# Kernel tuning notes

Hardware: AMD Instinct MI355X
Metric: run time of the kernel (lower is better)

## Reference

```python
import math
import jax, jax.numpy as jnp
from jax import lax

D_MODEL = 1024
BATCH = 2
SEQ = 8192
DEPTH = 1
DEC_BATCH = 32
DEC_SEQ = 4
PAST_LEN = 8192
PAGE_SIZE = 128

FOX_HEADS = 8
FOX_HEAD_DIM = 64
FOX_WIDTH = FOX_HEADS * FOX_HEAD_DIM
FORGET_BIAS_CENTER = 3.0
Q_BLOCK = 128
GDN_HEADS = 4
GDN_KEY_DIM = 128
GDN_VAL_DIM = 128
GDN_QK_WIDTH = GDN_HEADS * GDN_KEY_DIM
GDN_V_WIDTH = GDN_HEADS * GDN_VAL_DIM
GDN_CONV_WIDTH = 4
GDN_CONV_CH = 2 * GDN_QK_WIDTH + GDN_V_WIDTH
GDN_CHUNK = 64
D_FF = 4 * D_MODEL
PLE_DIM = 256
NORM_EPS = 1e-6
IN_SPLITS = (FOX_WIDTH, FOX_WIDTH, FOX_WIDTH, FOX_HEADS, GDN_CONV_CH, GDN_HEADS, GDN_HEADS, GDN_V_WIDTH, 2 * D_MODEL)
D_IN = 3 * FOX_WIDTH + FOX_HEADS + GDN_CONV_CH + 2 * GDN_HEADS + GDN_V_WIDTH + 2 * D_MODEL


def rmsnorm(x, g):
    xf = x.astype(jnp.float32)
    y = xf * lax.rsqrt(jnp.mean(xf * xf, axis=-1, keepdims=True) + NORM_EPS)
    return (y * g.astype(jnp.float32)).astype(x.dtype)


def l2norm(x):
    xf = x.astype(jnp.float32)
    return xf * lax.rsqrt(jnp.sum(xf * xf, axis=-1, keepdims=True) + NORM_EPS)


def split_columns(proj):
    outs = []
    start = 0
    for width in IN_SPLITS:
        outs.append(proj[..., start:start + width])
        start += width
    return outs


def fox_prompt_attend(q, k, v, logf):
    b, seq_len, h, dh = q.shape
    n_blocks = seq_len // Q_BLOCK
    cum = jnp.cumsum(logf, axis=1).transpose(0, 2, 1)
    q_blocks = jnp.moveaxis(q.reshape(b, n_blocks, Q_BLOCK, h, dh), 1, 0)
    cum_blocks = jnp.moveaxis(cum.reshape(b, h, n_blocks, Q_BLOCK), 2, 0)
    key_pos = jnp.arange(seq_len)
    scale = dh ** -0.5

    def one_block(args):
        blk, q_i, cum_i = args
        s = jnp.einsum('bqhd,bkhd->bhqk', q_i, k).astype(jnp.float32) * scale
        s = s + cum_i[..., :, None] - cum[:, :, None, :]
        q_pos = blk * Q_BLOCK + jnp.arange(Q_BLOCK)
        s = jnp.where(q_pos[:, None] >= key_pos[None, :], s, -jnp.inf)
        p = jax.nn.softmax(s, axis=-1).astype(v.dtype)
        return jnp.einsum('bhqk,bkhd->bqhd', p, v)

    out = lax.map(one_block, (jnp.arange(n_blocks), q_blocks, cum_blocks))
    return jnp.moveaxis(out, 0, 1).reshape(b, seq_len, h, dh)


def fox_sample_attend(q, k, v, logf, k_pool, v_pool, logf_pool, page_table):
    b, s_new, h, dh = q.shape
    n_pages = page_table.shape[1]
    past = n_pages * k_pool.shape[1]
    k_past = k_pool[page_table].reshape(b, past, h, dh)
    v_past = v_pool[page_table].reshape(b, past, h, dh)
    lf_past = logf_pool[page_table].reshape(b, past, h)
    k_all = jnp.concatenate([k_past.astype(k.dtype), k], axis=1)
    v_all = jnp.concatenate([v_past.astype(v.dtype), v], axis=1)
    cum = jnp.cumsum(jnp.concatenate([lf_past.astype(jnp.float32), logf], axis=1), axis=1).transpose(0, 2, 1)
    s = jnp.einsum('bqhd,bkhd->bhqk', q, k_all).astype(jnp.float32) * (dh ** -0.5)
    s = s + cum[:, :, past:, None] - cum[:, :, None, :]
    q_pos = past + jnp.arange(s_new)
    key_pos = jnp.arange(past + s_new)
    s = jnp.where(q_pos[:, None] >= key_pos[None, :], s, -jnp.inf)
    p = jax.nn.softmax(s, axis=-1).astype(v.dtype)
    return jnp.einsum('bhqk,bkhd->bqhd', p, v_all)


def causal_short_conv(x, buf, w):
    seq_len = x.shape[1]
    xp = jnp.concatenate([buf.astype(x.dtype), x], axis=1)
    y = w[0] * xp[:, 0:seq_len]
    for i in range(1, GDN_CONV_WIDTH):
        y = y + w[i] * xp[:, i:i + seq_len]
    return jax.nn.silu(y), xp[:, seq_len:]


def gated_delta_chunked(q, k, v, g, beta, s0):
    b, seq_len, h, dk = q.shape
    dv = v.shape[-1]
    c = math.gcd(seq_len, GDN_CHUNK)
    n = seq_len // c

    def to_chunks(a):
        a = a.reshape((b, n, c, h) + a.shape[3:])
        return jnp.moveaxis(a, 3, 1)

    qc, kc, vc, gc, bc = (to_chunks(a) for a in (q, k, v, g, beta))
    cum = jnp.cumsum(gc, axis=-1)
    idx = jnp.arange(c)
    causal = idx[:, None] >= idx[None, :]
    strict = idx[:, None] > idx[None, :]
    decay = jnp.exp(jnp.where(causal, cum[..., :, None] - cum[..., None, :], -jnp.inf))
    k_beta = kc * bc[..., None]
    amat = jnp.where(strict, jnp.einsum('bhnid,bhnjd->bhnij', k_beta, kc) * decay, 0.0)
    eye = jnp.eye(c, dtype=amat.dtype)
    tmat = lax.linalg.triangular_solve(amat + eye, jnp.broadcast_to(eye, amat.shape), left_side=True, lower=True)
    u = tmat @ (vc * bc[..., None])
    w = tmat @ (k_beta * jnp.exp(cum)[..., None])
    qk = jnp.einsum('bhnid,bhnjd->bhnij', qc, kc) * decay
    q_dec = qc * jnp.exp(cum)[..., None]
    k_dec = kc * jnp.exp(cum[..., -1:] - cum)[..., None]
    chunk_decay = jnp.exp(cum[..., -1])

    def step(state, xs):
        u_n, w_n, qk_n, q_n, k_n, d_n = xs
        v_new = u_n - w_n @ state
        o_n = q_n @ state + qk_n @ v_new
        state = state * d_n[..., None, None] + jnp.einsum('bhck,bhcv->bhkv', k_n, v_new)
        return state, o_n

    xs = tuple(jnp.moveaxis(a, 2, 0) for a in (u, w, qk, q_dec, k_dec, chunk_decay))
    s_final, o = lax.scan(step, s0, xs)
    o = jnp.moveaxis(jnp.moveaxis(o, 0, 2), 1, 3).reshape(b, seq_len, h, dv)
    return o, s_final


def hybrid_layer(x, ple, lw, attend_fn, conv_buf, ssm_state):
    b, seq_len, _ = x.shape
    f32 = jnp.float32
    xn = rmsnorm(x, lw['norm_mix_g'])
    proj = xn @ lw['w_in']
    fq, fk, fv, ff, gqkv, ga, gb, gz, gates = split_columns(proj)
    fq = rmsnorm(fq.reshape(b, seq_len, FOX_HEADS, FOX_HEAD_DIM), lw['fox_q_norm_g'])
    fk = rmsnorm(fk.reshape(b, seq_len, FOX_HEADS, FOX_HEAD_DIM), lw['fox_k_norm_g'])
    fv = fv.reshape(b, seq_len, FOX_HEADS, FOX_HEAD_DIM)
    logf = jax.nn.log_sigmoid((ff + lw['fox_f_bias']).astype(f32))
    o_a = attend_fn(fq, fk, fv, logf).reshape(b, seq_len, FOX_WIDTH)
    conv_out, conv_new = causal_short_conv(gqkv, conv_buf, lw['gdn_conv_w'])
    gq = conv_out[..., :GDN_QK_WIDTH].reshape(b, seq_len, GDN_HEADS, GDN_KEY_DIM)
    gk = conv_out[..., GDN_QK_WIDTH:2 * GDN_QK_WIDTH].reshape(b, seq_len, GDN_HEADS, GDN_KEY_DIM)
    gv = conv_out[..., 2 * GDN_QK_WIDTH:].reshape(b, seq_len, GDN_HEADS, GDN_VAL_DIM).astype(f32)
    gq = l2norm(gq) * (GDN_KEY_DIM ** -0.5)
    gk = l2norm(gk)
    log_decay = -jnp.exp(lw['gdn_a_log'].astype(f32)) * jax.nn.softplus(ga.astype(f32) + lw['gdn_dt_bias'].astype(f32))
    beta = jax.nn.sigmoid(gb.astype(f32))
    o_b, ssm_new = gated_delta_chunked(gq, gk, gv, log_decay, beta, ssm_state.astype(f32))
    o_b = rmsnorm(o_b, lw['gdn_out_norm_g']) * jax.nn.silu(gz.reshape(b, seq_len, GDN_HEADS, GDN_VAL_DIM).astype(f32))
    o_b = o_b.reshape(b, seq_len, GDN_V_WIDTH).astype(x.dtype)
    gate_a, gate_b = jnp.split(jax.nn.sigmoid(gates), 2, axis=-1)
    merged = gate_a * (o_a @ lw['w_branch_a']) + gate_b * (o_b @ lw['w_branch_b'])
    x = x + merged @ lw['w_out']
    h = rmsnorm(x, lw['norm_mlp_g'])
    x = x + jnp.square(jax.nn.relu(h @ lw['w_up'])) @ lw['w_down']
    ple_gate = jax.nn.sigmoid(rmsnorm(x, lw['norm_ple_g']) @ lw['w_ple_gate'])
    x = x + ple_gate * (ple @ lw['w_ple'])
    return x, (fk, fv, logf, conv_new, ssm_new)


def setup_inputs(seed: int = 0) -> dict:
    key = jax.random.key(seed)
    ks = jax.random.split(key, 32)
    f32 = jnp.float32
    n_pages = PAST_LEN // PAGE_SIZE
    n_used = DEC_BATCH * n_pages
    n_pool = n_used + (n_used + 3) // 4

    def nrm(k, shape, scale):
        return jax.random.normal(k, shape, f32) * scale

    dt = jnp.exp(jax.random.uniform(ks[16], (DEPTH, GDN_HEADS), f32, math.log(1e-3), math.log(1e-1)))
    return {
        'x_prompt': nrm(ks[0], (BATCH, SEQ, D_MODEL), 1.0),
        'x_sample': nrm(ks[1], (DEC_BATCH, DEC_SEQ, D_MODEL), 1.0),
        'p_prompt': nrm(ks[2], (DEPTH, BATCH, SEQ, PLE_DIM), 1.0),
        'p_sample': nrm(ks[3], (DEPTH, DEC_BATCH, DEC_SEQ, PLE_DIM), 1.0),
        'cache_k': nrm(ks[4], (DEPTH, n_pool, PAGE_SIZE, FOX_HEADS, FOX_HEAD_DIM), 1.0),
        'cache_v': nrm(ks[5], (DEPTH, n_pool, PAGE_SIZE, FOX_HEADS, FOX_HEAD_DIM), 1.0),
        'cache_logf': jax.nn.log_sigmoid(FORGET_BIAS_CENTER + nrm(ks[6], (DEPTH, n_pool, PAGE_SIZE, FOX_HEADS), 1.0)),
        'state_conv': nrm(ks[7], (DEPTH, DEC_BATCH, GDN_CONV_WIDTH - 1, GDN_CONV_CH), 1.0),
        'state_ssm': nrm(ks[8], (DEPTH, DEC_BATCH, GDN_HEADS, GDN_KEY_DIM, GDN_VAL_DIM), 0.3),
        'page_table': jax.random.permutation(ks[9], n_pool)[:n_used].reshape(DEC_BATCH, n_pages).astype(jnp.int32),
        'norm_mix_g': 1.0 + nrm(ks[10], (DEPTH, D_MODEL), 0.02),
        'w_in': nrm(ks[11], (DEPTH, D_MODEL, D_IN), D_MODEL ** -0.5),
        'fox_f_bias': FORGET_BIAS_CENTER + nrm(ks[12], (DEPTH, FOX_HEADS), 0.5),
        'fox_q_norm_g': 1.0 + nrm(ks[13], (DEPTH, FOX_HEAD_DIM), 0.02),
        'fox_k_norm_g': 1.0 + nrm(ks[14], (DEPTH, FOX_HEAD_DIM), 0.02),
        'gdn_conv_w': nrm(ks[15], (DEPTH, GDN_CONV_WIDTH, GDN_CONV_CH), GDN_CONV_WIDTH ** -0.5),
        'gdn_a_log': jnp.log(jax.random.uniform(ks[17], (DEPTH, GDN_HEADS), f32, 1.0, 16.0)),
        'gdn_dt_bias': dt + jnp.log(-jnp.expm1(-dt)),
        'gdn_out_norm_g': 1.0 + nrm(ks[18], (DEPTH, GDN_VAL_DIM), 0.02),
        'w_branch_a': nrm(ks[19], (DEPTH, FOX_WIDTH, D_MODEL), FOX_WIDTH ** -0.5),
        'w_branch_b': nrm(ks[20], (DEPTH, GDN_V_WIDTH, D_MODEL), GDN_V_WIDTH ** -0.5),
        'w_out': nrm(ks[21], (DEPTH, D_MODEL, D_MODEL), D_MODEL ** -0.5),
        'norm_mlp_g': 1.0 + nrm(ks[22], (DEPTH, D_MODEL), 0.02),
        'w_up': nrm(ks[23], (DEPTH, D_MODEL, D_FF), D_MODEL ** -0.5),
        'w_down': nrm(ks[24], (DEPTH, D_FF, D_MODEL), D_FF ** -0.5),
        'norm_ple_g': 1.0 + nrm(ks[25], (DEPTH, D_MODEL), 0.02),
        'w_ple_gate': nrm(ks[26], (DEPTH, D_MODEL, D_MODEL), D_MODEL ** -0.5),
        'w_ple': nrm(ks[27], (DEPTH, PLE_DIM, D_MODEL), PLE_DIM ** -0.5),
    }


def reference(x_prompt, x_sample, p_prompt, p_sample, cache_k, cache_v, cache_logf, state_conv, state_ssm, page_table,
              norm_mix_g, w_in, fox_f_bias, fox_q_norm_g, fox_k_norm_g, gdn_conv_w, gdn_a_log, gdn_dt_bias,
              gdn_out_norm_g, w_branch_a, w_branch_b, w_out, norm_mlp_g, w_up, w_down, norm_ple_g, w_ple_gate, w_ple):
    y_prompt = x_prompt
    y_sample = x_sample
# ... rest of the reference not shown
```

## Files before the change

### kernel.hip

```cpp
#include <hip/hip_runtime.h>
#include <cstdio>
#include <cstdint>
#include <cmath>

constexpr int D = 1024, SEQ = 8192, NB = 2, MP = NB * SEQ;
constexpr int DB = 32, DS = 4, MS = DB * DS;
constexpr int MT = MP + MS, MPAD = 16640;
constexpr int FH = 8, FD = 64, FW = 512;
constexpr int GH = 4, GK = 128, GV = 128, CCH = 1536, CW = 4;
constexpr int DFF = 4096, PLE = 256, DIN = 5648;
constexpr int PAST = 8192, PAGE = 128, NPAGES = 64;
constexpr int NIN = 5888;
constexpr float EPS = 1e-6f;
constexpr float C2 = 0.125f * 1.4426950408889634f;
constexpr float LOG2E = 1.4426950408889634f;

constexpr size_t OFF_YP = 0, OFF_YS = 16777216, OFF_KP = 16908288, OFF_VP = 25296896, OFF_LFP = 33685504, OFF_CVP = 33816576,
                 OFF_SSP = 33825792, OFF_KS = 33956864, OFF_VS = 34022400, OFF_LFS = 34087936, OFF_CVS = 34088960, OFF_SSS = 34236416, OUT_TOTAL = 36333568;

constexpr size_t MiB = 1u << 20;
constexpr size_t WS_CTL = 0, CTL_ZERO_BYTES = 1 * MiB;
constexpr size_t WS_WIN = 2 * MiB, WS_WAB = 14 * MiB, WS_WOUT = 16 * MiB, WS_WUP = 18 * MiB, WS_WDN = 26 * MiB, WS_WGT = 34 * MiB, WS_WPL = 36 * MiB;
constexpr size_t WS_XN = 40 * MiB, WS_QB = 74 * MiB, WS_KB = 91 * MiB, WS_VB = 108 * MiB, WS_GQ = 126 * MiB, WS_GZ = 176 * MiB, WS_GT = 194 * MiB;
constexpr size_t WS_GAB = 260 * MiB, WS_LGF = 261 * MiB, WS_CUM = 262 * MiB, WS_OAB = 264 * MiB, WS_MRG = 298 * MiB, WS_X1 = 332 * MiB, WS_X1B = 398 * MiB;
// ... 556 lines not shown
        if (r < I_B) { const int kb = r / 32, nb = r % 32; p0_transpose_item(F.in[20], D, WAB, D, 512, 64 * kb, 32 * nb, 32 * nb, nullptr, scr, F.lane); continue; } r -= I_B;
        if (r < I_O) { const int kb = r / 32, nb = r % 32; p0_transpose_item(F.in[21], D, WOUT, D, 0, 64 * kb, 32 * nb, 32 * nb, nullptr, scr, F.lane); continue; } r -= I_O;
        if (r < I_UP) { const int kb = r / 128, nb = r % 128; p0_transpose_item(F.in[23], DFF, WUP, D, 0, 64 * kb, 32 * nb, 32 * nb, F.in[22], scr, F.lane); continue; } r -= I_UP;
        if (r < I_DN) { const int kb = r / 32, nb = r % 32; p0_transpose_item(F.in[24], D, WDN, DFF, 0, 64 * kb, 32 * nb, 32 * nb, nullptr, scr, F.lane); continue; } r -= I_DN;
        if (r < I_G) { const int kb = r / 32, nb = r % 32; p0_transpose_item(F.in[26], D, WGT, D, 0, 64 * kb, 32 * nb, 32 * nb, F.in[25], scr, F.lane); continue; } r -= I_G;
        { const int kb = r / 32, nb = r % 32; p0_transpose_item(F.in[27], D, WPL, PLE, 0, 64 * kb, 32 * nb, 32 * nb, nullptr, scr, F.lane); }
    }
    { const int gt = F.vcu * (NWAVES * 64) + F.tid;
      if (gt < 16 * D) { const int r = gt / D, k = gt % D; const int col = r < 8 ? 1536 + r : (r < 12 ? 3080 + (r - 8) : 3084 + (r - 12));
          WIN[(size_t)(5632 + r) * D + k] = (bf16)f2bf(F.in[11][(size_t)k * DIN + col]); } }
    { bf16* XN = (bf16*)(F.ws + WS_XN); const GAS f32x4* gr = (const GAS f32x4*)F.in[10] + F.lane; f32x4 g[4];
#pragma unroll
      for (int j = 0; j < 4; ++j) g[j] = gr[64 * j];
      for (int m0 = gw; m0 < MT; m0 += 2 * NGW) {
          const int m1 = m0 + NGW; const bool two = m1 < MT;
          const float* x0 = m0 < MP ? F.in[0] + (size_t)m0 * D : F.in[1] + (size_t)(m0 - MP) * D;
          const float* x1 = !two ? x0 : (m1 < MP ? F.in[0] + (size_t)m1 * D : F.in[1] + (size_t)(m1 - MP) * D);
          const GAS f32x4* r0 = (const GAS f32x4*)x0 + F.lane; const GAS f32x4* r1 = (const GAS f32x4*)x1 + F.lane; f32x4 v0[4], v1[4]; float s0 = 0.f, s1 = 0.f;
#pragma unroll
          for (int j = 0; j < 4; ++j) { v0[j] = r0[64 * j]; v1[j] = r1[64 * j]; }
#pragma unroll
          for (int j = 0; j < 4; ++j) { s0 += (v0[j].x * v0[j].x + v0[j].y * v0[j].y) + (v0[j].z * v0[j].z + v0[j].w * v0[j].w); s1 += (v1[j].x * v1[j].x + v1[j].y * v1[j].y) + (v1[j].z * v1[j].z + v1[j].w * v1[j].w); }
          const float rs0 = __builtin_amdgcn_rsqf(wave_sum(s0) * (1.f / D) + EPS), rs1 = __builtin_amdgcn_rsqf(wave_sum(s1) * (1.f / D) + EPS);
          GAS unsigned long long* o0 = (GAS unsigned long long*)(XN + (size_t)m0 * D) + F.lane;
#pragma unroll
          for (int j = 0; j < 4; ++j) { const f32x4 y = v0[j] * rs0 * g[j]; o0[64 * j] = (unsigned long long)pk2(y.x, y.y) | ((unsigned long long)pk2(y.z, y.w) << 32); }
          if (two) { GAS unsigned long long* o1 = (GAS unsigned long long*)(XN + (size_t)m1 * D) + F.lane;
#pragma unroll
              for (int j = 0; j < 4; ++j) { const f32x4 y = v1[j] * rs1 * g[j]; o1[64 * j] = (unsigned long long)pk2(y.x, y.y) | ((unsigned long long)pk2(y.z, y.w) << 32); } }
      } }
    { bf16* PLB = (bf16*)(F.ws + WS_PLB);
      for (int m0 = gw; m0 < MT; m0 += 4 * NGW) { f32x4 v[4];
#pragma unroll
          for (int k = 0; k < 4; ++k) { const int m = m0 + k * NGW; if (m < MT) { const float* pr = m < MP ? F.in[2] + (size_t)m * PLE : F.in[3] + (size_t)(m - MP) * PLE; v[k] = *((const GAS f32x4*)pr + F.lane); } }
#pragma unroll
          for (int k = 0; k < 4; ++k) { const int m = m0 + k * NGW; if (m < MT) *((GAS unsigned long long*)(PLB + (size_t)m * PLE) + F.lane) = (unsigned long long)pk2(v[k].x, v[k].y) | ((unsigned long long)pk2(v[k].z, v[k].w) << 32); } } }
    { float* PT = (float*)(F.ws + WS_SFX);
      for (int u = gw; u < DB * NPAGES; u += NGW) { const int page = F.page_table[u]; const f32x4* src = (const f32x4*)(F.in[6] + (size_t)page * PAGE * FH) + F.lane * 4;
          const f32x4 a = src[0], b2 = src[1], c = src[2], d = src[3];
          f32x4 lo = a + c, hi = b2 + d;
#pragma unroll
          for (int o = 1; o < 64; o <<= 1) {
#pragma unroll
              for (int i = 0; i < 4; ++i) { lo[i] += __shfl_xor(lo[i], o); hi[i] += __shfl_xor(hi[i], o); } }
          if (F.lane == 0) { *(f32x4*)(PT + (size_t)u * FH) = lo; *(f32x4*)(PT + (size_t)u * FH + 4) = hi; } } }
}

constexpr float DC_T2 = 48.f;
constexpr int DP_STRIDE = 68;
#define DPPF(v, ctrl) __builtin_bit_cast(float, __builtin_amdgcn_update_dpp(0, __builtin_bit_cast(int, (v)), (ctrl), 0xf, 0xf, true))
__device__ __forceinline__ float red16(float v) { v += DPPF(v, 0xB1); v += DPPF(v, 0x4E); v += DPPF(v, 0x141); v += DPPF(v, 0x140); return v; }
__device__ __forceinline__ int wave_fetch(Frame& F, int qi, int lane) { unsigned v = 0; if (lane == 0) v = __hip_atomic_fetch_add((unsigned*)(F.ctl + CW_Q + 64 * qi), 1u, __ATOMIC_RELAXED, __HIP_MEMORY_SCOPE_AGENT); return (int)__builtin_amdgcn_readfirstlane(v); }
constexpr int DEC_XL_OFF = 110592, DEC_XL_WAVE = 640;
__device__ __forceinline__ void decode_unit(Frame& F, int unit, int h) {
    int tid_o = threadIdx.x; asm volatile("" : "+v"(tid_o));
    const int s = unit >> 6, pg = unit & 63, wv = __builtin_amdgcn_readfirstlane(tid_o >> 6), lane = tid_o & 63, dc = lane & 15, sub = lane >> 4;
    const bf16* QB = (const bf16*)(F.ws + WS_QB); const bf16* KB = (const bf16*)(F.ws + WS_KB); const float* LGF = (const float*)(F.ws + WS_LGF);
    const float* PT = (const float*)(F.ws + WS_SFX);
    const int page = F.page_table[s * NPAGES + pg];
    const float* kp = F.in[4] + (size_t)page * PAGE * FW + h * 64 + dc * 4; const float* vp = F.in[5] + (size_t)page * PAGE * FW + h * 64 + dc * 4;
    v2u qw[4], kw[4]; float lg[4];
#pragma unroll
    for (int j = 0; j < 4; ++j) { const size_t row = MP + s * 4 + j; qw[j] = *(const v2u*)(QB + row * FW + h * 64 + dc * 4); kw[j] = *(const v2u*)(KB + row * FW + h * 64 + dc * 4); lg[j] = LGF[row * 8 + h]; }
    const float pt = (lane > pg) ? PT[((size_t)s * NPAGES + lane) * FH + h] : 0.f;
    const float* lp = F.in[6] + (size_t)page * PAGE * FH + h; const float l0 = lp[(size_t)lane * FH], l1 = lp[(size_t)(64 + lane) * FH];
    f32x4 kx[32];
#pragma unroll
    for (int i = 0; i < 32; ++i) kx[i] = __builtin_nontemporal_load((const f32x4*)(kp + (size_t)(4 * i + sub) * FW));
    float q[4][4], xself[4], cnew[4];
    { float run = 0.f;
#pragma unroll
      for (int j = 0; j < 4; ++j) {
          q[j][0] = bflo(qw[j].x); q[j][1] = bfhi(qw[j].x); q[j][2] = bflo(qw[j].y); q[j][3] = bfhi(qw[j].y);
          xself[j] = red16(q[j][0] * bflo(kw[j].x) + q[j][1] * bfhi(kw[j].x) + q[j][2] * bflo(kw[j].y) + q[j][3] * bfhi(kw[j].y));
          run += lg[j]; cnew[j] = run * LOG2E; } }
    LAS float* xl = (LAS float*)(F.lds + DEC_XL_OFF) + wv * DEC_XL_WAVE; LAS float* sfl = xl + 512;
    float pm[4] = {-INFINITY, -INFINITY, -INFINITY, -INFINITY};
    { const float off = wave_sum(pt);
      float s0 = l0, s1 = l1;
#pragma unroll
      for (int o = 1; o < 64; o <<= 1) { const float t0 = __shfl_down(s0, o), t1 = __shfl_down(s1, o); if (lane + o < 64) { s0 += t0; s1 += t1; } }
      const float tot1 = __shfl(s1, 0);
      sfl[64 + lane] = (off + s1 - l1) * LOG2E; sfl[lane] = (off + tot1 + s0 - l0) * LOG2E; }
    LDS_WAIT();
#pragma unroll
    for (int i = 0; i < 32; ++i) { float d[4]; const float sf = sfl[4 * i + sub];
#pragma unroll
        for (int j = 0; j < 4; ++j) { d[j] = red16(q[j][0] * kx[i][0] + q[j][1] * kx[i][1] + q[j][2] * kx[i][2] + q[j][3] * kx[i][3]) + sf + cnew[j]; pm[j] = fmaxf(pm[j], d[j]); }
        if (dc == 0) *(LAS f32x4*)(xl + (4 * i + sub) * 4) = (f32x4){d[0], d[1], d[2], d[3]}; }
    bool need = false;
#pragma unroll
    for (int j = 0; j < 4; ++j) { pm[j] = fmaxf(pm[j], __shfl_xor(pm[j], 16)); pm[j] = fmaxf(pm[j], __shfl_xor(pm[j], 32)); need = need || (pm[j] >= xself[j] - DC_T2); }
    float* dp = (float*)(F.ws + WS_DPART) + ((size_t)((s * FH + h) * NPAGES + pg) * 4) * DP_STRIDE;
    if (!need) { if (lane < 4) { dp[lane * DP_STRIDE] = -INFINITY; dp[lane * DP_STRIDE + 1] = 0.f; } return; }
    float o[4][4] = {}, l[4] = {0.f, 0.f, 0.f, 0.f};
    LDS_WAIT();
#pragma unroll 1
    for (int qt = 0; qt < 4; ++qt) {
        f32x4 vx[8];
#pragma unroll
        for (int i = 0; i < 8; ++i) { const int pos = 4 * (8 * qt + i) + sub; vx[i] = __builtin_nontemporal_load((const f32x4*)(vp + (size_t)pos * FW)); }
#pragma unroll
        for (int i = 0; i < 8; ++i) { const f32x4 xv = *(const LAS f32x4*)(xl + (4 * (8 * qt + i) + sub) * 4);
#pragma unroll
            for (int j = 0; j < 4; ++j) { const float p = __builtin_amdgcn_exp2f(xv[j] - pm[j]); l[j] += p;
                o[j][0] += p * vx[i][0]; o[j][1] += p * vx[i][1]; o[j][2] += p * vx[i][2]; o[j][3] += p * vx[i][3]; } }
    }
#pragma unroll
    for (int j = 0; j < 4; ++j) { l[j] += __shfl_xor(l[j], 16); l[j] += __shfl_xor(l[j], 32);
#pragma unroll
        for (int d = 0; d < 4; ++d) { o[j][d] += __shfl_xor(o[j][d], 16); o[j][d] += __shfl_xor(o[j][d], 32); }
        if (sub == 0) *(f32x4*)(dp + j * DP_STRIDE + 4 + dc * 4) = (f32x4){o[j][0], o[j][1], o[j][2], o[j][3]};
        if (lane == 0) { dp[j * DP_STRIDE] = pm[j]; dp[j * DP_STRIDE + 1] = l[j]; } }
}
__device__ __forceinline__ void decode_combine_row(Frame& F, int rowid) {
    const int s = rowid >> 5, h = (rowid >> 2) & 7, j = rowid & 3, lane = F.lane;
    const bf16* QB = (const bf16*)(F.ws + WS_QB); const float* LGF = (const float*)(F.ws + WS_LGF);
    const float* dp = (const float*)(F.ws + WS_DPART) + ((size_t)((s * FH + h) * NPAGES) * 4 + j) * DP_STRIDE;
    const size_t row = MP + s * 4 + j;
    const float qd = bf2f(QB[row * FW + h * 64 + lane]);
    float xn[4], cum[4]; { float run = 0.f;
#pragma unroll
      for (int i = 0; i < 4; ++i) { run += LGF[(MP + s * 4 + i) * 8 + h]; cum[i] = run * LOG2E; } }
    float m = -INFINITY;
#pragma unroll
    for (int i = 0; i < 4; ++i) { const float kd = F.out[OFF_KS + (size_t)(s * 4 + i) * FW + h * 64 + lane]; float d = wave_sum(qd * kd) + cum[j] - cum[i]; xn[i] = (i <= j) ? d : -INFINITY; m = fmaxf(m, xn[i]); }
    const float pmv = dp[(size_t)lane * 4 * DP_STRIDE], plv = dp[(size_t)lane * 4 * DP_STRIDE + 1];
    float mm = (plv > 0.f) ? pmv : -INFINITY;
#pragma unroll
    for (int o = 1; o < 64; o <<= 1) mm = fmaxf(mm, __shfl_xor(mm, o));
    m = fmaxf(m, mm);
    float acc = 0.f, l = 0.f;
#pragma unroll
    for (int i = 0; i < 4; ++i) { const float p = __builtin_amdgcn_exp2f(xn[i] - m); l += p; acc += p * F.out[OFF_VS + (size_t)(s * 4 + i) * FW + h * 64 + lane]; }
    for (int pg = 0; pg < NPAGES; ++pg) { const float pl = __shfl(plv, pg); if (pl > 0.f) { const float f = __builtin_amdgcn_exp2f(__shfl(pmv, pg) - m); l += pl * f; acc += f * dp[(size_t)pg * 4 * DP_STRIDE + 4 + lane]; } }
    ((bf16*)(F.ws + WS_OAB))[row * D + h * 64 + lane] = (bf16)f2bf(acc / l);
}
constexpr size_t GU_WF = 0, GU_QD = 16384, GU_KDT = 32768, GU_QKM = 49152, GU_U = 57344, GU_DEC = 90112, GU_BYTES = 90368;
static_assert(WS_GDN + (size_t)1024 * GU_BYTES <= WS_OG, "gdn ws");
constexpr int G1_QS = 0, G1_KS = 17408, G1_KB = 34816, G1_VB = 55296, G1_A = 75776, G1_T = 93184, G1_QK = 102400, G1_SC = 110592, G1_TF = 111616  , G1_WST = 0  ;
constexpr int G1_PQ = 272, G1_PX = 320, G1_PA = 272, G1_PT = 144;

__device__ __forceinline__ f32x16 mfma32(bf16x8 a, bf16x8 b, f32x16 c) { return __builtin_amdgcn_mfma_f32_32x32x16_bf16(a, b, c, 0, 0, 0); }
__device__ __forceinline__ int crow(int r, int hi) { return (r & 3) + 8 * (r >> 2) + 4 * hi; }
__device__ __forceinline__ s16x4 tr_read(unsigned lds_addr) { s16x4 r; asm volatile("ds_read_b64_tr_b16 %0, %1\n\ts_waitcnt lgkmcnt(0)" : "=&v"(r) : "v"(lds_addr) : "memory"); return r; }

struct PrepIn { v4u xr[3][4][2]; float s0, s1, s2, s3; };
__device__ __forceinline__ void prep_load(Frame& F, PrepIn& in, int unit, int tid) {
    const int bh = unit >> 7, n = unit & 127, b = bh >> 2, h = bh & 3, lane = tid & 63;
    const bf16* GQ = (const bf16*)(F.ws + WS_GQ); const float* GAB = (const float*)(F.ws + WS_GAB); const size_t row0 = (size_t)b * SEQ + (size_t)n * 64;
    in.s0 = 0.f; in.s1 = 0.f; in.s2 = 0.f; in.s3 = 0.f;
    if (tid < 64) { in.s0 = GAB[(row0 + lane) * 8 + h]; in.s1 = GAB[(row0 + lane) * 8 + 4 + h]; }
    else if (tid < 64 + 384) { const int c = tid - 64, ch = (c >> 7) * 512 + h * 128 + (c & 127); const float* cw = F.in[15]; in.s0 = cw[ch]; in.s1 = cw[CCH + ch]; in.s2 = cw[2 * CCH + ch]; in.s3 = cw[3 * CCH + ch]; }
    const int i = tid >> 3, sg = tid & 7;
#pragma unroll
    for (int X = 0; X < 3; ++X)
#pragma unroll
        for (int d = 0; d < 4; ++d) { const int tok = n * 64 + i - 3 + d; const int cbase = X * 512 + h * 128 + sg * 16;
            if (tok >= 0) { in.xr[X][d][0] = *(const v4u*)(GQ + ((size_t)b * SEQ + tok) * CCH + cbase); in.xr[X][d][1] = *(const v4u*)(GQ + ((size_t)b * SEQ + tok) * CCH + cbase + 8); }
            else { in.xr[X][d][0] = (v4u){0u, 0u, 0u, 0u}; in.xr[X][d][1] = (v4u){0u, 0u, 0u, 0u}; } }
}
template <int VAR>
__device__ __forceinline__ void gdn_prep_unit(Frame& F, int unit, PrepIn& in, int next_unit) {
    const int bh = unit >> 7, n = unit & 127, b = bh >> 2, h = bh & 3;
    int tid_o = threadIdx.x; asm volatile("" : "+v"(tid_o));
    const int tid = tid_o, lane = tid & 63, wave = __builtin_amdgcn_readfirstlane(tid >> 6);
    LAS unsigned char* L = F.lds + RING_OFF;
    LAS float* sc = (LAS float*)(L + G1_SC);
    const bf16* GQ = (const bf16*)(F.ws + WS_GQ); const float* GAB = (const float*)(F.ws + WS_GAB);
    const size_t row0 = (size_t)b * SEQ + (size_t)n * 64;
    unsigned char* gu = F.ws + WS_GDN + (size_t)unit * GU_BYTES;
    __syncthreads();
    if (wave == 0) {
        const float g = in.s0, be = in.s1;
        float c = g;
#pragma unroll
        for (int o = 1; o < 64; o <<= 1) { const float t = __shfl_up(c, o); if (lane >= o) c += t; }
        const float cl = __shfl(c, 63);
        sc[lane] = c; sc[64 + lane] = be; sc[128 + lane] = __expf(c); sc[192 + lane] = __expf(cl - c);
        if (lane == 0) *(float*)(gu + GU_DEC) = __expf(cl);
    } else if (tid < 64 + 384) {
        const int c = tid - 64;
        *(LAS float*)(L + G1_TF + (0 * 384 + c) * 4) = in.s0; *(LAS float*)(L + G1_TF + (1 * 384 + c) * 4) = in.s1; *(LAS float*)(L + G1_TF + (2 * 384 + c) * 4) = in.s2; *(LAS float*)(L + G1_TF + (3 * 384 + c) * 4) = in.s3;
    }
    __syncthreads();
    {
        const int i = tid >> 3, sg = tid & 7;
        const float ecum = sc[128 + i], beta = sc[64 + i];
#pragma unroll
        for (int X = 0; X < 3; ++X) {
            float y[16];
#pragma unroll
            for (int c = 0; c < 16; ++c) y[c] = 0.f;
#pragma unroll
            for (int d = 0; d < 4; ++d) {
                const v4u x0 = in.xr[X][d][0], x1 = in.xr[X][d][1]; const LAS float* wl = (const LAS float*)(L + G1_TF) + d * 384 + X * 128 + sg * 16;
                const f32x4 w0 = *(const LAS f32x4*)(wl), w1 = *(const LAS f32x4*)(wl + 4), w2 = *(const LAS f32x4*)(wl + 8), w3 = *(const LAS f32x4*)(wl + 12);
                y[0] += w0[0] * bflo(x0.x); y[1] += w0[1] * bfhi(x0.x); y[2] += w0[2] * bflo(x0.y); y[3] += w0[3] * bfhi(x0.y);
                y[4] += w1[0] * bflo(x0.z); y[5] += w1[1] * bfhi(x0.z); y[6] += w1[2] * bflo(x0.w); y[7] += w1[3] * bfhi(x0.w);
                y[8] += w2[0] * bflo(x1.x); y[9] += w2[1] * bfhi(x1.x); y[10] += w2[2] * bflo(x1.y); y[11] += w2[3] * bfhi(x1.y);
                y[12] += w3[0] * bflo(x1.z); y[13] += w3[1] * bfhi(x1.z); y[14] += w3[2] * bflo(x1.w); y[15] += w3[3] * bfhi(x1.w);
            }
            float ss = 0.f;
#pragma unroll
            for (int c = 0; c < 16; ++c) { y[c] = y[c] * __builtin_amdgcn_rcpf(1.0f + __expf(-y[c])); ss += y[c] * y[c]; }
            if (X < 2) {
                ss += __shfl_xor(ss, 1); ss += __shfl_xor(ss, 2); ss += __shfl_xor(ss, 4);
                float rn = __builtin_amdgcn_rsqf(ss + EPS); if (X == 0) rn *= 0.08838834764831845f;
#pragma unroll
                for (int c = 0; c < 16; ++c) y[c] *= rn;
            }
            if (X == 0) {
                v4u a, c2; a.x = pk2(y[0], y[1]); a.y = pk2(y[2], y[3]); a.z = pk2(y[4], y[5]); a.w = pk2(y[6], y[7]); c2.x = pk2(y[8], y[9]); c2.y = pk2(y[10], y[11]); c2.z = pk2(y[12], y[13]); c2.w = pk2(y[14], y[15]);
                *(LAS v4u*)(L + G1_QS + i * G1_PQ + sg * 32) = a; *(LAS v4u*)(L + G1_QS + i * G1_PQ + sg * 32 + 16) = c2;
                v4u d0, d1; d0.x = pk2(y[0] * ecum, y[1] * ecum); d0.y = pk2(y[2] * ecum, y[3] * ecum); d0.z = pk2(y[4] * ecum, y[5] * ecum); d0.w = pk2(y[6] * ecum, y[7] * ecum);
                d1.x = pk2(y[8] * ecum, y[9] * ecum); d1.y = pk2(y[10] * ecum, y[11] * ecum); d1.z = pk2(y[12] * ecum, y[13] * ecum); d1.w = pk2(y[14] * ecum, y[15] * ecum);
                const int mt = i >> 4, fr = i & 15, s = sg >> 1, fq0 = (sg & 1) * 2;
                *(v4u*)(gu + GU_QD + ((size_t)((mt * 4 + s) * 64 + fq0 * 16 + fr)) * 16) = d0;
                *(v4u*)(gu + GU_QD + ((size_t)((mt * 4 + s) * 64 + (fq0 + 1) * 16 + fr)) * 16) = d1;
            } else if (X == 1) {
                v4u a, c2; a.x = pk2(y[0], y[1]); a.y = pk2(y[2], y[3]); a.z = pk2(y[4], y[5]); a.w = pk2(y[6], y[7]); c2.x = pk2(y[8], y[9]); c2.y = pk2(y[10], y[11]); c2.z = pk2(y[12], y[13]); c2.w = pk2(y[14], y[15]);
                *(LAS v4u*)(L + G1_KS + i * G1_PQ + sg * 32) = a; *(LAS v4u*)(L + G1_KS + i * G1_PQ + sg * 32 + 16) = c2;
                const float f = beta * ecum;
                a.x = pk2(y[0] * f, y[1] * f); a.y = pk2(y[2] * f, y[3] * f); a.z = pk2(y[4] * f, y[5] * f); a.w = pk2(y[6] * f, y[7] * f); c2.x = pk2(y[8] * f, y[9] * f); c2.y = pk2(y[10] * f, y[11] * f); c2.z = pk2(y[12] * f, y[13] * f); c2.w = pk2(y[14] * f, y[15] * f);
                *(LAS v4u*)(L + G1_KB + i * G1_PX + sg * 32) = a; *(LAS v4u*)(L + G1_KB + i * G1_PX + sg * 32 + 16) = c2;
            } else {
                v4u a, c2; a.x = pk2(y[0] * beta, y[1] * beta); a.y = pk2(y[2] * beta, y[3] * beta); a.z = pk2(y[4] * beta, y[5] * beta); a.w = pk2(y[6] * beta, y[7] * beta);
                c2.x = pk2(y[8] * beta, y[9] * beta); c2.y = pk2(y[10] * beta, y[11] * beta); c2.z = pk2(y[12] * beta, y[13] * beta); c2.w = pk2(y[14] * beta, y[15] * beta);
                *(LAS v4u*)(L + G1_VB + i * G1_PX + sg * 32) = a; *(LAS v4u*)(L + G1_VB + i * G1_PX + sg * 32 + 16) = c2;
            }
        }
    }
    if (next_unit >= 0) prep_load(F, in, next_unit, tid);
    __syncthreads();
    if (VAR == 2) return;
    {
        const int which = wave >> 2, ti = (wave >> 1) & 1, tj = wave & 1, r = lane & 31, hh = lane >> 5;
        const LAS unsigned char* Ap = L + (which ? G1_QS : G1_KS) + (32 * ti + r) * G1_PQ + hh * 16;
        const LAS unsigned char* Bp = L + G1_KS + (32 * tj + r) * G1_PQ + hh * 16;
        f32x16 acc = {};
#pragma unroll
        for (int s = 0; s < 8; ++s) acc = mfma32(*(const LAS bf16x8*)(Ap + s * 32), *(const LAS bf16x8*)(Bp + s * 32), acc);
        const int j = 32 * tj + r; const float cj = sc[j];
        if (which == 0) {
#pragma unroll
            for (int reg = 0; reg < 16; ++reg) { const int i = 32 * ti + crow(reg, hh); const float v = (i > j) ? sc[64 + i] * acc[reg] * __expf(sc[i] - cj) : 0.f;
                *(LAS float*)(L + G1_A + i * G1_PA + j * 4) = v; }
        } else {
#pragma unroll
            for (int reg = 0; reg < 16; ++reg) { const int i = 32 * ti + crow(reg, hh); const float v = (i >= j) ? acc[reg] * __expf(sc[i] - cj) : 0.f;
                *(LAS unsigned short*)(L + G1_QK + i * 128 + j * 2) = (unsigned short)f2bf(v); }
        }
    }
    __syncthreads();
    if (wave == 0 && VAR != 1) {
        const int bk = lane >> 4, c = lane & 15; float t[16];
#pragma unroll
        for (int i = 0; i < 16; ++i) {
            float a = (c == i) ? 1.f : 0.f;
#pragma unroll
            for (int j4 = 0; j4 < (i + 3) / 4; ++j4) { const f32x4 av = *(const LAS f32x4*)(L + G1_A + (16 * bk + i) * G1_PA + (16 * bk + 4 * j4) * 4);
#pragma unroll
                for (int q = 0; q < 4; ++q) { const int j = 4 * j4 + q; if (j < i) a -= av[q] * t[j]; } }
            t[i] = a;
            *(LAS float*)(L + G1_TF + (16 * bk + i) * G1_PA + (16 * bk + c) * 4) = a;
        }
    } else if (wave != 0) {
        const int t7 = tid - 64;
        for (int e = t7; e < 6 * 256; e += 448) { const int bq = e >> 8, w = e & 255; const int br = bq < 3 ? 0 : (bq < 5 ? 1 : 2), bc = bq < 3 ? bq + 1 : (bq < 5 ? bq - 1 : 3);
            *(LAS float*)(L + G1_TF + (16 * br + (w >> 4)) * G1_PA + (16 * bc + (w & 15)) * 4) = 0.f; }
        for (int e = t7; e < 512; e += 448) {
            const int i = e >> 3, j0 = (e & 7) * 8; const v4u v = *(const LAS v4u*)(L + G1_QK + i * 128 + j0 * 2);
            const int mt = i >> 4, fr = i & 15, s = j0 >> 5, fq = (j0 & 31) >> 3;
            *(v4u*)(gu + GU_QKM + (size_t)((mt * 2 + s) * 64 + fq * 16 + fr) * 16) = v; }
        for (int e = t7; e < 1024; e += 448) {
            const int dk = e & 127, i0 = (e >> 7) * 8; unsigned short v[8];
#pragma unroll
            for (int q = 0; q < 8; ++q) v[q] = (unsigned short)f2bf(bf2f(*(const LAS unsigned short*)(L + G1_KS + (i0 + q) * G1_PQ + dk * 2)) * sc[192 + i0 + q]);
            v4u o; o.x = v[0] | ((unsigned)v[1] << 16); o.y = v[2] | ((unsigned)v[3] << 16); o.z = v[4] | ((unsigned)v[5] << 16); o.w = v[6] | ((unsigned)v[7] << 16);
            const int mt = dk >> 4, fr = dk & 15, s = i0 >> 5, fq = (i0 & 31) >> 3;
            *(v4u*)(gu + GU_KDT + (size_t)((mt * 2 + s) * 64 + fq * 16 + fr) * 16) = o; }
    }
    __syncthreads();
    if (VAR != 1) {
        const int i16 = lane & 15, kk = lane >> 4;
        if (wave < 2) {
// ... 530 lines not shown
    if (F.tid == 0) { __builtin_amdgcn_fence(__ATOMIC_RELEASE, "agent"); asm volatile("s_waitcnt vmcnt(0)" ::: "memory");
        (void)__hip_atomic_fetch_add((unsigned*)(F.ctl + CW_PROG + 64 * 16), 1u, __ATOMIC_RELAXED, __HIP_MEMORY_SCOPE_AGENT); }
}
__device__ __forceinline__ void p2_wait(Frame& F, unsigned* tmo) {
    if (F.tid == 0) { unsigned sp = 0;
        while (__hip_atomic_load((unsigned*)(F.ctl + CW_PROG + 64 * 16), __ATOMIC_RELAXED, __HIP_MEMORY_SCOPE_AGENT) < (unsigned)F.G) { __builtin_amdgcn_s_sleep(2);
            if ((++sp & 255u) == 0u) { if (__hip_atomic_load(tmo, __ATOMIC_RELAXED, __HIP_MEMORY_SCOPE_AGENT)) break; if (sp > (1u << 20)) { atomicAdd(tmo, 1u); break; } } }
        __builtin_amdgcn_fence(__ATOMIC_ACQUIRE, "agent"); asm volatile("s_waitcnt vmcnt(0)" ::: "memory"); }
    __syncthreads();
}
__global__ void __launch_bounds__(NWAVES * 64, 2) mk_fwd(Args args) {
    extern __shared__ __attribute__((aligned(16))) unsigned char lds[];
    Frame F;
    F.lds = (LAS unsigned char*)lds;
    F.MISC = (volatile LAS unsigned*)(F.lds + MISC_OFF);
    F.tid = threadIdx.x; F.lane = F.tid & 63; F.wave = __builtin_amdgcn_readfirstlane(F.tid >> 6);
    F.G = gridDim.x; { const int bx = blockIdx.x; F.vcu = (F.G % 8 == 0) ? (bx % 8) * (F.G / 8) + bx / 8 : bx; }
    F.ws = args.ws; F.out = args.out; F.ctl = (gu32*)(args.ws + WS_CTL);
#pragma unroll
    for (int i = 0; i < 28; ++i) F.in[i] = (const float*)args.in[i];
    F.page_table = (const int*)args.in[9];
    for (int u = F.tid; u < (LDS_BYTES - LDSCTL_OFF) / 4; u += NWAVES * 64) ((LAS unsigned*)(F.lds + LDSCTL_OFF))[u] = 0u;
    __syncthreads();
    XcdBarrier bar; bar.bar = (unsigned*)(F.ctl + CW_BAR); bar.x = 0; bar.st = nullptr;
    if (MK_N_LAUNCHES == 1) bar = xcd_barrier_post((unsigned*)(F.ctl + CW_BAR), F.MISC + 8);
#define GRID_BAR() do { if (MK_N_LAUNCHES == 1) xcd_barrier(bar); } while (0)
    const int lo = args.ph_lo, hi = args.ph_hi;
#ifndef PH_MASK
#define PH_MASK 0x3ff
#endif
#define IN(k) (((PH_MASK >> (k)) & 1) && lo <= (k) && (k) < hi)
#define BOTH(k) (IN(k) && IN((k) + 1))
    unsigned char* ws = args.ws;
    bf16* XN = (bf16*)(ws + WS_XN); bf16* QB = (bf16*)(ws + WS_QB); bf16* KB = (bf16*)(ws + WS_KB); bf16* VB = (bf16*)(ws + WS_VB);
    bf16* GQ = (bf16*)(ws + WS_GQ); bf16* GZ = (bf16*)(ws + WS_GZ); bf16* GT = (bf16*)(ws + WS_GT);
    float* GAB = (float*)(ws + WS_GAB); float* LGF = (float*)(ws + WS_LGF);
    bf16* OAB = (bf16*)(ws + WS_OAB); bf16* MRG = (bf16*)(ws + WS_MRG); float* X1 = (float*)(ws + WS_X1); bf16* X1B = (bf16*)(ws + WS_X1B);
    bf16* HB = (bf16*)(ws + WS_HB); float* X2 = (float*)(ws + WS_X2); bf16* X2B = (bf16*)(ws + WS_X2B); bf16* PL = (bf16*)(ws + WS_PL);
    float* SS1 = (float*)(F.ctl + CW_SS1); float* SS2 = (float*)(F.ctl + CW_SS2);

    if (IN(0)) { p0_prologue(F); if (BOTH(0)) GRID_BAR(); }
    if (IN(1)) {
        pg8::Gemm g{XN, (const bf16*)(ws + WS_WIN), MPAD, NIN, D}; pg8::QueueOrder S; S.init(MPAD, NIN, (unsigned*)(F.ctl + CW_Q + 64 * 6), F.MISC + 12);
        { LAS float* par = (LAS float*)(F.lds + MISC_OFF + 256);
          if (F.tid < 64) { par[F.tid] = F.in[13][F.tid]; par[64 + F.tid] = F.in[14][F.tid]; }
          if (F.tid < 8) par[128 + F.tid] = F.in[12][F.tid];
          if (F.tid < 4) { par[136 + F.tid] = -__expf(F.in[16][F.tid]); par[140 + F.tid] = F.in[17][F.tid]; }
          __syncthreads(); }
        pg8::EpiIn E{QB, KB, VB, GQ, GZ, GT, GAB, LGF, F.out, (const LAS float*)(F.lds + MISC_OFF + 256)};
        pg8::gemm_phase<pg8::EpiIn, pg8::QueueOrder, true, true>(F.lds + RING_OFF, g, S, E);
        if (BOTH(1)) GRID_BAR();
    }
    if (IN(2)) {
        { PrepIn pin; if (F.vcu < 1024) prep_load(F, pin, F.vcu, F.tid);
          for (int u = F.vcu; u < 1024; u += F.G) gdn_prep_unit<0>(F, u, pin, (u + F.G < 1024) ? u + F.G : -1); }
        if (F.vcu < NB * 128) fox_cumsum_seg(F, F.vcu);
        conv_out_job(F);
        if (BOTH(2)) p2_publish(F);
    }
    if (IN(3)) {
        { const int su = (F.G == 256) ? (((F.vcu & 31) < 4) ? (F.vcu >> 5) * 4 + (F.vcu & 31) : -1) : (F.vcu < 32 ? F.vcu : -1);
          if (su >= 0) { if (lo <= 2) p2_wait(F, (unsigned*)(F.ctl + CW_BAR) + XB_TMO); gdn_scan_unit<0>(F, su); } }
        for (;;) { const int u = q_fetch(F, 0); if (u >= DB * GH) break; gdn_sample_unit(F, u); }
        for (;;) { const int u2 = q_fetch(F, 1); if (u2 >= DB * NPAGES / 2) break; decode_unit(F, 2 * u2, F.wave); decode_unit(F, 2 * u2 + 1, F.wave); }
        float qkb;
        { const float a = fabsf(F.in[13][F.lane]), c = fabsf(F.in[14][F.lane]); float ma = a, mc = c;
#pragma unroll
          for (int o = 1; o < 64; o <<= 1) { ma = fmaxf(ma, __shfl_xor(ma, o)); mc = fmaxf(mc, __shfl_xor(mc, o)); }
          qkb = 64.0f * ma * mc * C2 * 1.02f; }
        if (lo <= 2) p2_wait(F, (unsigned*)(F.ctl + CW_BAR) + XB_TMO);
        for (;;) { const int u = q_fetch(F, 2); if (u >= NB * FH * 32) break; attn_unit(F, ((u & 15) << 5) | (31 - (u >> 4)), qkb); }
        if (BOTH(3)) GRID_BAR();
    }
    if (IN(4)) {
        for (int r = F.vcu * NWAVES + F.wave; r < DB * FH * DS; r += F.G * NWAVES) decode_combine_row(F, r);
        gdn_outnorm_rows(F);
        if (F.vcu >= F.G - 4) sample_zero_x2(F, F.vcu - (F.G - 4));
        if (BOTH(4)) GRID_BAR();
    }
    if (IN(5)) {
        { pg8::Gemm g{OAB, (const bf16*)(ws + WS_WAB), MP, D, D}; pg8::StaticOrder S; S.init(MP, D, F.G, (int)blockIdx.x);
          pg8::EpiMerge E{MRG, GT};
          pg8::gemm_phase<pg8::EpiMerge, pg8::StaticOrder, true, true>(F.lds + RING_OFF, g, S, E); }
        __syncthreads();
        { pg8::Gemm g{(const bf16*)(ws + WS_PLB), (const bf16*)(ws + WS_WPL), MP, D, PLE}; pg8::StaticOrder S; S.init(MP, D, F.G, (int)blockIdx.x);
          pg8::EpiBf<0> E{PL, D, nullptr};
          pg8::gemm_phase<pg8::EpiBf<0>, pg8::StaticOrder, true, true>(F.lds + RING_OFF, g, S, E); }
        sample_p5(F, (F.G == 256) ? (F.vcu & 31) * 8 + (F.vcu >> 5) : F.vcu);
        if (BOTH(5)) GRID_BAR();
    }
    if (IN(6)) {
        pg8::Gemm g{MRG, (const bf16*)(ws + WS_WOUT), MP, D, D}; pg8::StaticOrder S; S.init(MP, D, F.G, (int)blockIdx.x);
        pg8::EpiRes<false, false> E{F.in[0], X1B, SS1, nullptr};
        pg8::gemm_phase<pg8::EpiRes<false, false>, pg8::StaticOrder, true, true>(F.lds + RING_OFF, g, S, E);
        sample_p6(F, (F.G == 256) ? (((F.vcu & 31) < 16) ? (F.vcu & 31) * 8 + (F.vcu >> 5) : 1000) : F.vcu);
        if (BOTH(6)) GRID_BAR();
    }
    if (IN(7)) {
        pg8::Gemm g{X1B, (const bf16*)(ws + WS_WUP), MP, DFF, D}; pg8::StaticOrder S; S.init(MP, DFF, F.G, (int)blockIdx.x);
        pg8::EpiBf<2> E{HB, DFF, nullptr};
        pg8::gemm_phase<pg8::EpiBf<2>, pg8::StaticOrder, true, true>(F.lds + RING_OFF, g, S, E);
        sample_p7(F, F.vcu);
        if (BOTH(7)) GRID_BAR();
    }
    if (IN(8)) {
        { pg8::Gemm g{HB, (const bf16*)(ws + WS_WDN), MP, D, DFF}; pg8::StaticOrder S; S.init(MP, D, F.G, (int)blockIdx.x);
          pg8::EpiRes<true, true> E{X1B, X2B, SS2, SS1};
          pg8::gemm_phase<pg8::EpiRes<true, true>, pg8::StaticOrder, true, true>(F.lds + RING_OFF, g, S, E); }
        sample_p8(F, F.vcu);
        if (BOTH(8)) GRID_BAR();
    }
    if (IN(9)) {
        pg8::Gemm g{X2B, (const bf16*)(ws + WS_WGT), MP, D, D}; pg8::StaticOrder S; S.init(MP, D, F.G, (int)blockIdx.x);
        pg8::EpiFinal E{X2B, PL, SS2, F.out};
        pg8::gemm_phase<pg8::EpiFinal, pg8::StaticOrder, true, true>(F.lds + RING_OFF, g, S, E);
        sample_p9(F, (F.G == 256) ? (((F.vcu & 31) < 16) ? (F.vcu & 31) * 8 + (F.vcu >> 5) : 1000) : F.vcu);
    }
#undef IN
#undef BOTH
}

extern "C" void kernel_launch(void* const* d_in, const int* in_sizes, int n_in, void* d_out, int out_size, void* d_ws, size_t ws_size, hipStream_t stream) {
    static int grid = 0;
    if (grid == 0) {
// ... 19 lines not shown
```

Baseline: 1.022 ms.

## Interleave decode and prompt attention work per block, drop GDN prep prefetch

Phase 3 now has odd blocks run the prompt attention queue first and even blocks the paged decode queue first, so the two memory-heavy workloads run at the same time instead of back to back. The software prefetch of the next GDN prep unit's inputs is removed, and those loads now happen inside the unit. This frees registers at the cost of exposed load latency. A templated next-page K prefetch is added to decode_unit, but every call site uses PF=false, so it is dead code.

```diff
diff --git a/kernel.hip b/kernel.hip
--- a/kernel.hip
+++ b/kernel.hip
@@ -632,6 +632,7 @@
 __device__ __forceinline__ float red16(float v) { v += DPPF(v, 0xB1); v += DPPF(v, 0x4E); v += DPPF(v, 0x141); v += DPPF(v, 0x140); return v; }
 __device__ __forceinline__ int wave_fetch(Frame& F, int qi, int lane) { unsigned v = 0; if (lane == 0) v = __hip_atomic_fetch_add((unsigned*)(F.ctl + CW_Q + 64 * qi), 1u, __ATOMIC_RELAXED, __HIP_MEMORY_SCOPE_AGENT); return (int)__builtin_amdgcn_readfirstlane(v); }
 constexpr int DEC_XL_OFF = 110592, DEC_XL_WAVE = 640;
+template <bool PF>
 __device__ __forceinline__ void decode_unit(Frame& F, int unit, int h) {
     int tid_o = threadIdx.x; asm volatile("" : "+v"(tid_o));
     const int s = unit >> 6, pg = unit & 63, wv = __builtin_amdgcn_readfirstlane(tid_o >> 6), lane = tid_o & 63, dc = lane & 15, sub = lane >> 4;
@@ -647,6 +648,10 @@
     f32x4 kx[32];
 #pragma unroll
     for (int i = 0; i < 32; ++i) kx[i] = __builtin_nontemporal_load((const f32x4*)(kp + (size_t)(4 * i + sub) * FW));
+    float tch[4] = {0.f, 0.f, 0.f, 0.f};
+    if (PF) { const int pageN = F.page_table[s * NPAGES + pg + 1]; const float* kn = F.in[4] + (size_t)pageN * PAGE * FW + h * 64 + (lane & 3) * 16;
+#pragma unroll
+        for (int c = 0; c < 4; ++c) tch[c] = kn[(size_t)(16 * c + (lane >> 2)) * FW]; }
     float q[4][4], xself[4], cnew[4];
     { float run = 0.f;
 #pragma unroll
@@ -672,6 +677,7 @@
 #pragma unroll
     for (int j = 0; j < 4; ++j) { pm[j] = fmaxf(pm[j], __shfl_xor(pm[j], 16)); pm[j] = fmaxf(pm[j], __shfl_xor(pm[j], 32)); need = need || (pm[j] >= xself[j] - DC_T2); }
     float* dp = (float*)(F.ws + WS_DPART) + ((size_t)((s * FH + h) * NPAGES + pg) * 4) * DP_STRIDE;
+    if (PF) asm volatile("" :: "v"(tch[0]), "v"(tch[1]), "v"(tch[2]), "v"(tch[3]));
     if (!need) { if (lane < 4) { dp[lane * DP_STRIDE] = -INFINITY; dp[lane * DP_STRIDE + 1] = 0.f; } return; }
     float o[4][4] = {}, l[4] = {0.f, 0.f, 0.f, 0.f};
     LDS_WAIT();
@@ -725,23 +731,8 @@
 __device__ __forceinline__ int crow(int r, int hi) { return (r & 3) + 8 * (r >> 2) + 4 * hi; }
 __device__ __forceinline__ s16x4 tr_read(unsigned lds_addr) { s16x4 r; asm volatile("ds_read_b64_tr_b16 %0, %1\n\ts_waitcnt lgkmcnt(0)" : "=&v"(r) : "v"(lds_addr) : "memory"); return r; }
 
-struct PrepIn { v4u xr[3][4][2]; float s0, s1, s2, s3; };
-__device__ __forceinline__ void prep_load(Frame& F, PrepIn& in, int unit, int tid) {
-    const int bh = unit >> 7, n = unit & 127, b = bh >> 2, h = bh & 3, lane = tid & 63;
-    const bf16* GQ = (const bf16*)(F.ws + WS_GQ); const float* GAB = (const float*)(F.ws + WS_GAB); const size_t row0 = (size_t)b * SEQ + (size_t)n * 64;
-    in.s0 = 0.f; in.s1 = 0.f; in.s2 = 0.f; in.s3 = 0.f;
-    if (tid < 64) { in.s0 = GAB[(row0 + lane) * 8 + h]; in.s1 = GAB[(row0 + lane) * 8 + 4 + h]; }
-    else if (tid < 64 + 384) { const int c = tid - 64, ch = (c >> 7) * 512 + h * 128 + (c & 127); const float* cw = F.in[15]; in.s0 = cw[ch]; in.s1 = cw[CCH + ch]; in.s2 = cw[2 * CCH + ch]; in.s3 = cw[3 * CCH + ch]; }
-    const int i = tid >> 3, sg = tid & 7;
-#pragma unroll
-    for (int X = 0; X < 3; ++X)
-#pragma unroll
-        for (int d = 0; d < 4; ++d) { const int tok = n * 64 + i - 3 + d; const int cbase = X * 512 + h * 128 + sg * 16;
-            if (tok >= 0) { in.xr[X][d][0] = *(const v4u*)(GQ + ((size_t)b * SEQ + tok) * CCH + cbase); in.xr[X][d][1] = *(const v4u*)(GQ + ((size_t)b * SEQ + tok) * CCH + cbase + 8); }
-            else { in.xr[X][d][0] = (v4u){0u, 0u, 0u, 0u}; in.xr[X][d][1] = (v4u){0u, 0u, 0u, 0u}; } }
-}
 template <int VAR>
-__device__ __forceinline__ void gdn_prep_unit(Frame& F, int unit, PrepIn& in, int next_unit) {
+__device__ __forceinline__ void gdn_prep_unit(Frame& F, int unit) {
     const int bh = unit >> 7, n = unit & 127, b = bh >> 2, h = bh & 3;
     int tid_o = threadIdx.x; asm volatile("" : "+v"(tid_o));
     const int tid = tid_o, lane = tid & 63, wave = __builtin_amdgcn_readfirstlane(tid >> 6);
@@ -752,7 +743,7 @@
     unsigned char* gu = F.ws + WS_GDN + (size_t)unit * GU_BYTES;
     __syncthreads();
     if (wave == 0) {
-        const float g = in.s0, be = in.s1;
+        const float g = GAB[(row0 + lane) * 8 + h], be = GAB[(row0 + lane) * 8 + 4 + h];
         float c = g;
 #pragma unroll
         for (int o = 1; o < 64; o <<= 1) { const float t = __shfl_up(c, o); if (lane >= o) c += t; }
@@ -760,9 +751,18 @@
         sc[lane] = c; sc[64 + lane] = be; sc[128 + lane] = __expf(c); sc[192 + lane] = __expf(cl - c);
         if (lane == 0) *(float*)(gu + GU_DEC) = __expf(cl);
     } else if (tid < 64 + 384) {
-        const int c = tid - 64;
-        *(LAS float*)(L + G1_TF + (0 * 384 + c) * 4) = in.s0; *(LAS float*)(L + G1_TF + (1 * 384 + c) * 4) = in.s1; *(LAS float*)(L + G1_TF + (2 * 384 + c) * 4) = in.s2; *(LAS float*)(L + G1_TF + (3 * 384 + c) * 4) = in.s3;
-    }
+        const int c = tid - 64, ch = (c >> 7) * 512 + h * 128 + (c & 127); const float* cw = F.in[15];
+#pragma unroll
+        for (int d = 0; d < 4; ++d) *(LAS float*)(L + G1_TF + (d * 384 + c) * 4) = cw[d * CCH + ch];
+    }
+    v4u xr[3][4][2];
+    { const int i = tid >> 3, sg = tid & 7;
+#pragma unroll
+      for (int X = 0; X < 3; ++X)
+#pragma unroll
+        for (int d = 0; d < 4; ++d) { const int tok = n * 64 + i - 3 + d; const int cbase = X * 512 + h * 128 + sg * 16;
+            if (tok >= 0) { xr[X][d][0] = *(const v4u*)(GQ + ((size_t)b * SEQ + tok) * CCH + cbase); xr[X][d][1] = *(const v4u*)(GQ + ((size_t)b * SEQ + tok) * CCH + cbase + 8); }
+            else { xr[X][d][0] = (v4u){0u, 0u, 0u, 0u}; xr[X][d][1] = (v4u){0u, 0u, 0u, 0u}; } } }
     __syncthreads();
     {
         const int i = tid >> 3, sg = tid & 7;
@@ -774,7 +774,7 @@
             for (int c = 0; c < 16; ++c) y[c] = 0.f;
 #pragma unroll
             for (int d = 0; d < 4; ++d) {
-                const v4u x0 = in.xr[X][d][0], x1 = in.xr[X][d][1]; const LAS float* wl = (const LAS float*)(L + G1_TF) + d * 384 + X * 128 + sg * 16;
+                const v4u x0 = xr[X][d][0], x1 = xr[X][d][1]; const LAS float* wl = (const LAS float*)(L + G1_TF) + d * 384 + X * 128 + sg * 16;
                 const f32x4 w0 = *(const LAS f32x4*)(wl), w1 = *(const LAS f32x4*)(wl + 4), w2 = *(const LAS f32x4*)(wl + 8), w3 = *(const LAS f32x4*)(wl + 12);
                 y[0] += w0[0] * bflo(x0.x); y[1] += w0[1] * bfhi(x0.x); y[2] += w0[2] * bflo(x0.y); y[3] += w0[3] * bfhi(x0.y);
                 y[4] += w1[0] * bflo(x0.z); y[5] += w1[1] * bfhi(x0.z); y[6] += w1[2] * bflo(x0.w); y[7] += w1[3] * bfhi(x0.w);
@@ -811,7 +811,6 @@
             }
         }
     }
-    if (next_unit >= 0) prep_load(F, in, next_unit, tid);
     __syncthreads();
     if (VAR == 2) return;
     {
@@ -1448,8 +1447,7 @@
         if (BOTH(1)) GRID_BAR();
     }
     if (IN(2)) {
-        { PrepIn pin; if (F.vcu < 1024) prep_load(F, pin, F.vcu, F.tid);
-          for (int u = F.vcu; u < 1024; u += F.G) gdn_prep_unit<0>(F, u, pin, (u + F.G < 1024) ? u + F.G : -1); }
+        for (int u = F.vcu; u < 1024; u += F.G) gdn_prep_unit<0>(F, u);
         if (F.vcu < NB * 128) fox_cumsum_seg(F, F.vcu);
         conv_out_job(F);
         if (BOTH(2)) p2_publish(F);
@@ -1458,14 +1456,21 @@
         { const int su = (F.G == 256) ? (((F.vcu & 31) < 4) ? (F.vcu >> 5) * 4 + (F.vcu & 31) : -1) : (F.vcu < 32 ? F.vcu : -1);
           if (su >= 0) { if (lo <= 2) p2_wait(F, (unsigned*)(F.ctl + CW_BAR) + XB_TMO); gdn_scan_unit<0>(F, su); } }
         for (;;) { const int u = q_fetch(F, 0); if (u >= DB * GH) break; gdn_sample_unit(F, u); }
-        for (;;) { const int u2 = q_fetch(F, 1); if (u2 >= DB * NPAGES / 2) break; decode_unit(F, 2 * u2, F.wave); decode_unit(F, 2 * u2 + 1, F.wave); }
         float qkb;
         { const float a = fabsf(F.in[13][F.lane]), c = fabsf(F.in[14][F.lane]); float ma = a, mc = c;
 #pragma unroll
           for (int o = 1; o < 64; o <<= 1) { ma = fmaxf(ma, __shfl_xor(ma, o)); mc = fmaxf(mc, __shfl_xor(mc, o)); }
           qkb = 64.0f * ma * mc * C2 * 1.02f; }
-        if (lo <= 2) p2_wait(F, (unsigned*)(F.ctl + CW_BAR) + XB_TMO);
-        for (;;) { const int u = q_fetch(F, 2); if (u >= NB * FH * 32) break; attn_unit(F, ((u & 15) << 5) | (31 - (u >> 4)), qkb); }
+        const int attn_first = F.vcu & 1;
+#pragma unroll 1
+        for (int pass = 0; pass < 2; ++pass) {
+            if ((pass ^ attn_first) & 1) {
+                if (lo <= 2) p2_wait(F, (unsigned*)(F.ctl + CW_BAR) + XB_TMO);
+                for (;;) { const int u = q_fetch(F, 2); if (u >= NB * FH * 32) break; attn_unit(F, ((u & 15) << 5) | (31 - (u >> 4)), qkb); }
+            } else {
+                for (;;) { const int u2 = q_fetch(F, 1); if (u2 >= DB * NPAGES / 2) break; decode_unit<false>(F, 2 * u2, F.wave); decode_unit<false>(F, 2 * u2 + 1, F.wave); }
+            }
+        }
         if (BOTH(3)) GRID_BAR();
     }
     if (IN(4)) {
```

Result: no change. 1.012 ms (-1.0%).
